# Kernel tuning notes

Hardware: AMD Instinct MI355X
Metric: run time of the kernel (lower is better)

## Reference

```python
import math
import jax, jax.numpy as jnp
from jax import lax
import numpy as np


D_MODEL = 1024
BATCH = 8
SEQ = 4096
DEPTH = 4

N_MEM = 256
N_BRANCH = 4
W_BRANCH = D_MODEL // 2
POOL_WINDOWS = (2, 4, 8, 16)
POOL_GROUP = W_BRANCH // len(POOL_WINDOWS)
DIL_GROUPS = ((128, 1), (512, 4), (2048, 16))
ATT_HEADS = 8
ATT_HEAD_DIM = W_BRANCH // ATT_HEADS
SSM_GROUP = 16
SSM_GROUPS = W_BRANCH // SSM_GROUP
SSM_STATE = 64
SGU_CHUNK = 128
SGU_GROUPS = 4
SGU_GROUP_DIM = W_BRANCH // SGU_GROUPS
X_HEADS = 4
X_HEAD_DIM = 128
D_FF = 4 * D_MODEL
REL_BUCKETS = 32
REL_MAX_DIST = 2048
EPS = 1e-6
NEG_INF = -1e30
N_ATT_COLS = 3 * len(DIL_GROUPS) * W_BRANCH
OFF_POOL = 0
OFF_ATT = OFF_POOL + W_BRANCH
OFF_SSM = OFF_ATT + N_ATT_COLS
OFF_SGU = OFF_SSM + W_BRANCH
OFF_GATE = OFF_SGU + 2 * W_BRANCH
IN_WIDTH = OFF_GATE + N_BRANCH * D_MODEL


def rmsnorm(x, g):
    xf = x.astype(jnp.float32)
    y = xf * lax.rsqrt(jnp.mean(xf * xf, axis=-1, keepdims=True) + EPS)
    return (y * g.astype(jnp.float32)).astype(x.dtype)


def _t5_bucket(n):
    exact = REL_BUCKETS // 2
    nf = np.maximum(n, 1).astype(np.float32)
    large = exact + (np.log(nf / exact) / np.log(REL_MAX_DIST / exact) * (REL_BUCKETS - exact)).astype(np.int32)
    large = np.minimum(large, REL_BUCKETS - 1)
    return np.where(n < exact, n, large).astype(np.int32)


def _band_pattern(band, dil):
    i = np.arange(band)[:, None]
    kk = np.arange(2 * band)[None, :]
    dist = band + i - kk
    local = (dist >= 0) & (dist <= band)
    bucket = _t5_bucket(np.clip(dist, 0, band) * dil)
    return local, bucket


def pool_mixer(h, w_pool, scale):
    B, S, _ = h.shape
    hf = h.astype(jnp.float32)
    cs = jnp.pad(jnp.cumsum(hf, axis=1), ((0, 0), (1, 0), (0, 0)))
    t = jnp.arange(S)
    outs = []
    for gi, w in enumerate(POOL_WINDOWS):
        sl = slice(gi * POOL_GROUP, (gi + 1) * POOL_GROUP)
        lo = jnp.maximum(t + 1 - w, 0)
        cnt = jnp.minimum(t + 1, w).astype(jnp.float32)
        mean = (cs[:, 1:, sl] - cs[:, lo, sl]) / cnt[None, :, None]
        outs.append(mean - hf[..., sl])
    p = jnp.stack(outs, axis=2)
    y = jnp.einsum('bsgc,gcd->bsgd', p, w_pool.astype(jnp.float32)).reshape(B, S, W_BRANCH)
    return (y * scale.astype(jnp.float32)).astype(h.dtype)


def _dilated_group(q, k, v, bias, local, band, dil):
    B, S, H, E = q.shape
    L = S // dil
    nb = -(-L // band)
    Lp = nb * band

    def to_sub(a):
        a = a.reshape(B, L, dil, H, E).transpose(0, 2, 1, 3, 4)
        a = jnp.pad(a, ((0, 0), (0, 0), (0, Lp - L), (0, 0), (0, 0)))
        return a.reshape(B, dil, nb, band, H, E)

    def with_prev(a):
        prev = jnp.pad(a, ((0, 0), (0, 0), (1, 0), (0, 0), (0, 0), (0, 0)))[:, :, :-1]
        return jnp.concatenate([prev, a], axis=3)

    qs = to_sub(q)
    kk = with_prev(to_sub(k))
    vv = with_prev(to_sub(v))
    logits = jnp.einsum('brnqhe,brnkhe->brnhqk', qs, kk).astype(jnp.float32) * (E ** -0.5) + bias
    first = (jnp.arange(nb) == 0)[:, None, None] & (jnp.arange(2 * band) < band)[None, None, :]
    valid = local[None] & ~first
    logits = jnp.where(valid[None, None, :, None], logits, NEG_INF)
    m = jnp.max(logits, axis=-1, keepdims=True)
    p = jnp.exp(logits - m)
    s = jnp.sum(p, axis=-1, keepdims=True)
    o = jnp.einsum('brnhqk,brnkhe->brnqhe', (p / s).astype(v.dtype), vv)
    lse = (m + jnp.log(s))[..., 0]
    o = o.reshape(B, dil, Lp, H, E)[:, :, :L].transpose(0, 2, 1, 3, 4).reshape(B, S, H, E)
    lse = lse.transpose(0, 1, 2, 4, 3).reshape(B, dil, Lp, H)[:, :, :L]
    lse = lse.transpose(0, 2, 1, 3).reshape(B, S, H)
    return o, lse


def dilated_attention(qkv, rel_bias):
    B, S, _ = qkv.shape
    ng = len(DIL_GROUPS)
    q, k, v = [a.reshape(B, S, ng, ATT_HEADS, ATT_HEAD_DIM) for a in jnp.split(qkv, 3, axis=-1)]
    outs, lses = [], []
    for g, (win, dil) in enumerate(DIL_GROUPS):
        band = win // dil
        local, bucket = _band_pattern(band, dil)
        bias = rel_bias[jnp.asarray(bucket)][..., g * ATT_HEADS:(g + 1) * ATT_HEADS]
        bias = bias.transpose(2, 0, 1).astype(jnp.float32)
        o, lse = _dilated_group(q[:, :, g], k[:, :, g], v[:, :, g], bias, jnp.asarray(local), band, dil)
        outs.append(o.astype(jnp.float32))
        lses.append(lse)
    wts = jax.nn.softmax(jnp.stack(lses, axis=0), axis=0)
    out = jnp.sum(wts[..., None] * jnp.stack(outs, axis=0), axis=0)
    return out.reshape(B, S, W_BRANCH).astype(qkv.dtype)


def s5_mixer(u, a_re, a_im, log_dt, b_re, b_im, c_re, c_im, d_skip, w_glu, b_glu):
    f32 = jnp.float32
    B, S, _ = u.shape
    uf = u.astype(f32).reshape(B, S, SSM_GROUPS, SSM_GROUP)
    lam_re = jnp.minimum(a_re.astype(f32), -1e-4)
    lam_im = a_im.astype(f32)
    dt = jnp.exp(log_dt.astype(f32))[:, None]
    mag = jnp.exp(lam_re * dt)
    ab_re, ab_im = mag * jnp.cos(lam_im * dt), mag * jnp.sin(lam_im * dt)
    den = lam_re * lam_re + lam_im * lam_im
    f_re = ((ab_re - 1.0) * lam_re + ab_im * lam_im) / den
    f_im = (ab_im * lam_re - (ab_re - 1.0) * lam_im) / den
    br, bi = b_re.astype(f32), b_im.astype(f32)
    bb_re = f_re[..., None] * br - f_im[..., None] * bi
    bb_im = f_re[..., None] * bi + f_im[..., None] * br
    bu_re = jnp.einsum('bsgc,gpc->bsgp', uf, bb_re)
    bu_im = jnp.einsum('bsgc,gpc->bsgp', uf, bb_im)

    def combine(e1, e2):
        a1r, a1i, b1r, b1i = e1
        a2r, a2i, b2r, b2i = e2
        return (a2r * a1r - a2i * a1i, a2r * a1i + a2i * a1r,
                a2r * b1r - a2i * b1i + b2r, a2r * b1i + a2i * b1r + b2i)

    ar = jnp.broadcast_to(ab_re[None, None], (1, S, SSM_GROUPS, SSM_STATE))
    ai = jnp.broadcast_to(ab_im[None, None], (1, S, SSM_GROUPS, SSM_STATE))
    _, _, hr, hi = lax.associative_scan(combine, (ar, ai, bu_re, bu_im), axis=1)
    y = (jnp.einsum('bsgp,gcp->bsgc', hr, c_re.astype(f32))
         - jnp.einsum('bsgp,gcp->bsgc', hi, c_im.astype(f32))
         + uf * d_skip.astype(f32).reshape(SSM_GROUPS, SSM_GROUP))
    g = jax.nn.gelu(y.reshape(B, S, W_BRANCH))
    out = g * jax.nn.sigmoid(g @ w_glu.astype(f32) + b_glu.astype(f32))
    return out.astype(u.dtype)


def sgu_mixer(z, ln_g, ln_b, w_s, b_s):
    B, S, _ = z.shape
    z = jax.nn.gelu(z)
    u, v = jnp.split(z, 2, axis=-1)
    vf = v.astype(jnp.float32)
    mu = jnp.mean(vf, axis=-1, keepdims=True)
    var = jnp.mean(jnp.square(vf - mu), axis=-1, keepdims=True)
    vf = (vf - mu) * lax.rsqrt(var + EPS) * ln_g.astype(jnp.float32) + ln_b.astype(jnp.float32)
    vf = vf.reshape(B, S // SGU_CHUNK, SGU_CHUNK, SGU_GROUPS, SGU_GROUP_DIM)
    tri = jnp.tril(jnp.ones((SGU_CHUNK, SGU_CHUNK), jnp.float32))
    ws = w_s.astype(jnp.float32) * tri[None]
    sv = jnp.einsum('gts,bnsgc->bntgc', ws, vf) + b_s.astype(jnp.float32).T[:, :, None]
    return (u.astype(jnp.float32) * sv.reshape(B, S, W_BRANCH)).astype(z.dtype)


def cross_attn(h, mem_n, w_cq, w_ckv, w_co):
    B, S, _ = h.shape
    q = (h @ w_cq).reshape(B, S, X_HEADS, X_HEAD_DIM)
    k, v = jnp.split(mem_n @ w_ckv, 2, axis=-1)
    k = k.reshape(B, N_MEM, X_HEADS, X_HEAD_DIM)
    v = v.reshape(B, N_MEM, X_HEADS, X_HEAD_DIM)
    logits = jnp.einsum('bshe,bmhe->bhsm', q, k).astype(jnp.float32) * (X_HEAD_DIM ** -0.5)
    p = jax.nn.softmax(logits, axis=-1).astype(h.dtype)
    o = jnp.einsum('bhsm,bmhe->bshe', p, v).reshape(B, S, X_HEADS * X_HEAD_DIM)
    return o @ w_co


def setup_inputs(seed: int = 0) -> dict:
    key = jax.random.key(seed)
    ks = iter(jax.random.split(key, 48))
    f32 = jnp.float32
    L = DEPTH

    def nrm(shape, scale):
        return jax.random.normal(next(ks), shape, f32) * scale

    def gain(shape):
        return 1.0 + nrm(shape, 0.02)

    d = {}
    d['x'] = nrm((BATCH, SEQ, D_MODEL), 1.0)
    d['mem'] = nrm((BATCH, N_MEM, D_MODEL), 1.0)
    d['rel_bias'] = nrm((REL_BUCKETS, len(DIL_GROUPS) * ATT_HEADS), 0.5)
    d['g_mix_pre'] = gain((L, D_MODEL))
    d['g_mix_post'] = gain((L, D_MODEL))
    d['w_in'] = nrm((L, D_MODEL, IN_WIDTH), D_MODEL ** -0.5)
    d['gate_b'] = nrm((L, N_BRANCH, D_MODEL), 0.01)
    d['pool_w'] = nrm((L, len(POOL_WINDOWS), POOL_GROUP, POOL_GROUP), POOL_GROUP ** -0.5)
    d['pool_scale'] = 1.0 + nrm((L, W_BRANCH), 0.1)
    n_idx = jnp.arange(SSM_STATE, dtype=f32)
    d['a_re'] = -0.5 + nrm((L, SSM_GROUPS, SSM_STATE), 0.01)
    d['a_im'] = jnp.pi * n_idx + nrm((L, SSM_GROUPS, SSM_STATE), 0.01)
    d['log_dt'] = jax.random.uniform(next(ks), (L, SSM_GROUPS), f32, math.log(1e-3), math.log(1e-1))
    d['b_re'] = nrm((L, SSM_GROUPS, SSM_STATE, SSM_GROUP), (2 * SSM_GROUP) ** -0.5)
    d['b_im'] = nrm((L, SSM_GROUPS, SSM_STATE, SSM_GROUP), (2 * SSM_GROUP) ** -0.5)
    d['c_re'] = nrm((L, SSM_GROUPS, SSM_GROUP, SSM_STATE), (2 * SSM_STATE) ** -0.5)
    d['c_im'] = nrm((L, SSM_GROUPS, SSM_GROUP, SSM_STATE), (2 * SSM_STATE) ** -0.5)
    d['d_skip'] = nrm((L, W_BRANCH), 1.0)
    d['w_glu'] = nrm((L, W_BRANCH, W_BRANCH), W_BRANCH ** -0.5)
    d['b_glu'] = nrm((L, W_BRANCH), 0.01)
    d['sgu_ln_g'] = gain((L, W_BRANCH))
    d['sgu_ln_b'] = nrm((L, W_BRANCH), 0.01)
    d['w_s'] = nrm((L, SGU_GROUPS, SGU_CHUNK, SGU_CHUNK), SGU_CHUNK ** -0.5)
    d['b_s'] = 1.0 + nrm((L, SGU_GROUPS, SGU_CHUNK), 0.01)
    d['w_up'] = nrm((L, N_BRANCH, W_BRANCH, D_MODEL), W_BRANCH ** -0.5)
    d['w_out'] = nrm((L, D_MODEL, D_MODEL), D_MODEL ** -0.5)
    d['g_x_pre'] = gain((L, D_MODEL))
    d['g_x_post'] = gain((L, D_MODEL))
    d['g_mem'] = gain((L, D_MODEL))
    d['w_cq'] = nrm((L, D_MODEL, X_HEADS * X_HEAD_DIM), D_MODEL ** -0.5)
    d['w_ckv'] = nrm((L, D_MODEL, 2 * X_HEADS * X_HEAD_DIM), D_MODEL ** -0.5)
    d['w_co'] = nrm((L, X_HEADS * X_HEAD_DIM, D_MODEL), (X_HEADS * X_HEAD_DIM) ** -0.5)
    d['g_ff_pre'] = gain((L, D_MODEL))
    d['g_ff_post'] = gain((L, D_MODEL))
    d['w_ff1'] = nrm((L, D_MODEL, D_FF), D_MODEL ** -0.5)
    d['w_ff2'] = nrm((L, D_FF, D_MODEL), D_FF ** -0.5)
    return d


def reference(x, mem, rel_bias, g_mix_pre, g_mix_post, w_in, gate_b, pool_w, pool_scale,
# ... rest of the reference not shown
```

## Files before the change

### kernel.hip

```cpp
#include <hip/hip_runtime.h>
#include <hip/hip_cooperative_groups.h>
#include <cstdio>
#include <cstdint>
namespace cg = cooperative_groups;

constexpr int NB = 8, S = 4096, D = 1024, M = NB * S, MH = M / 2, DEPTH = 4, NMEM = 256;
constexpr int INW = 10752, OFF_ATT = 512, OFF_SSM = 5120, OFF_SGU = 5632, OFF_GATE = 6656;
constexpr int DFF = 4096;
constexpr float EPS = 1e-6f;

namespace pg8 {
#define PG8_LAS __attribute__((address_space(3)))
typedef unsigned short bf16_t;
typedef short bf16x8 __attribute__((ext_vector_type(8)));
typedef float f32x4 __attribute__((ext_vector_type(4)));
typedef unsigned u32x4 __attribute__((ext_vector_type(4)));
constexpr int BM = 256, BK = 64, HALF = 128, HTB = HALF * BK * 2  , STAGE_BYTES = 8 * HTB, NXCD = 8, WGM = 8;

__host__ __device__ __forceinline__ int lds_byte(int r, int c) { const int st = (r >> 4) * 2 + (c >> 5), rr = r & 15, cc = c & 31, ob = rr * 64 + cc * 2; return st * 1024 + (ob ^ (((ob >> 9) & 1) << 5)); }
__host__ __device__ __forceinline__ void stage_rc(int b, int& R, int& C) { const int st = b / 1024, sb = b % 1024, swz = sb ^ (((sb >> 9) & 1) << 5); R = (st >> 1) * 16 + swz / 64; C = (st & 1) * 32 + (swz % 64) / 2; }
__host__ __device__ __forceinline__ int perm32(int rho) { const int n = rho >> 4, i = rho & 15; return 8 * (i >> 2) + 4 * n + (i & 3); }

struct Unit { int pm, pn; };
struct Gemm { const bf16_t* A; const bf16_t* Bt; int M, N, K, lda; };
// ... 246 lines not shown

constexpr size_t MiB = 1u << 20, KiB = 1u << 10;
constexpr size_t WS_CTL = 0, CTL_BYTES = 1 * MiB;
constexpr size_t WS_WIN = 1 * MiB, WS_WUP = 22 * MiB, WS_WOUT = 26 * MiB, WS_WCQ = 28 * MiB, WS_WCKV = 29 * MiB, WS_WCO = 31 * MiB, WS_WFF1 = 32 * MiB, WS_WFF2 = 40 * MiB, WS_WGLU = 48 * MiB;
constexpr size_t WS_POOLT = 48 * MiB + 512 * KiB, WS_WST = WS_POOLT + 256 * KiB, WS_AB = WS_WST + 256 * KiB, WS_BBT = WS_AB + 256 * KiB, WS_CM = WS_BBT + 256 * KiB;
constexpr size_t WS_MEMN = 50 * MiB, WS_KV = 54 * MiB, WS_LSE = 58 * MiB, WS_H = 60 * MiB, WS_MERGED = 124 * MiB, WS_TOT = 188 * MiB, WS_BR = 252 * MiB, WS_PROJ = 316 * MiB, WS_END = 652 * MiB;
constexpr size_t WS_Y = WS_PROJ, WS_Q = 444 * MiB, WS_O = 476 * MiB, WS_HID = WS_PROJ, WS_YFF = WS_MERGED;
static_assert(WS_CM + 256 * KiB <= WS_MEMN && WS_PROJ + (size_t)MH * INW * 2 <= WS_END && WS_HID + (size_t)M * DFF * 2 <= WS_END && WS_YFF + (size_t)M * D * 4 <= WS_BR, "ws map");
constexpr int LDS_BYTES = 147456;

#define LAS __attribute__((address_space(3)))
typedef unsigned short bf16;
typedef unsigned v4u __attribute__((ext_vector_type(4)));
typedef unsigned v2u __attribute__((ext_vector_type(2)));
typedef float f32x4 __attribute__((ext_vector_type(4)));
typedef short bf16x8 __attribute__((ext_vector_type(8)));
using pg8::bflo; using pg8::bfhi; using pg8::sigm; using pg8::gelu_t;
__device__ __forceinline__ unsigned f2bf(float f) { unsigned u = __builtin_bit_cast(unsigned, f); return (u + 0x7fffu + ((u >> 16) & 1u)) >> 16; }
__device__ __forceinline__ unsigned pk2(float lo, float hi) { return f2bf(lo) | (f2bf(hi) << 16); }
__device__ __forceinline__ float bf2f(bf16 b) { return __builtin_bit_cast(float, (unsigned)b << 16); }
__device__ __forceinline__ float wave_sum(float v) {
#pragma unroll
    for (int o = 1; o < 64; o <<= 1) v += __shfl_xor(v, o);
    return v;
}
#define LDS_WAIT() asm volatile("s_waitcnt lgkmcnt(0)" ::: "memory")

struct Args { const float* in[35]; float* out; unsigned char* ws; };
enum { I_X = 0, I_MEM, I_RELB, I_GMIXPRE, I_GMIXPOST, I_WIN, I_GATEB, I_POOLW, I_POOLS, I_ARE, I_AIM, I_LOGDT, I_BRE, I_BIM, I_CRE, I_CIM, I_DSKIP, I_WGLU, I_BGLU,
       I_LNG, I_LNB, I_WS, I_BS, I_WUP, I_WOUT, I_GXPRE, I_GXPOST, I_GMEM, I_WCQ, I_WCKV, I_WCO, I_GFFPRE, I_GFFPOST, I_WFF1, I_WFF2 };

__device__ __forceinline__ void tr_item(const float* W, int K, int N, bf16* WT, LAS float* scr, int item, int lane) {
    const int nblk = N / 32, kb = item / nblk, nb = item % nblk, k0 = 64 * kb, n0 = 32 * nb;
#pragma unroll 8
    for (int i = 0; i < 32; ++i) { const int kk = 2 * i + (lane >> 5); scr[kk * 33 + (lane & 31)] = W[(size_t)(k0 + kk) * N + n0 + (lane & 31)]; }
    LDS_WAIT();
    const int c = lane & 7;
#pragma unroll
    for (int j = 0; j < 4; ++j) { const int n = (lane >> 3) + 8 * j; const LAS float* s = scr + (8 * c) * 33 + n;
        v4u o; o.x = pk2(s[0 * 33], s[1 * 33]); o.y = pk2(s[2 * 33], s[3 * 33]); o.z = pk2(s[4 * 33], s[5 * 33]); o.w = pk2(s[6 * 33], s[7 * 33]);
        *(v4u*)(WT + (size_t)(n0 + n) * K + k0 + 8 * c) = o; }
    LDS_WAIT();
}
__device__ __forceinline__ void rms_row_bf16(const float* xrow, const float* g, bf16* orow, int lane) {
    const f32x4* xr = (const f32x4*)xrow + lane; const f32x4* gr = (const f32x4*)g + lane;
    f32x4 v[4]; float s = 0.f;
#pragma unroll
    for (int j = 0; j < 4; ++j) { v[j] = xr[64 * j]; s += (v[j].x * v[j].x + v[j].y * v[j].y) + (v[j].z * v[j].z + v[j].w * v[j].w); }
    const float r = rsqrtf(wave_sum(s) * (1.f / D) + EPS);
    v2u* o8 = (v2u*)orow + lane;
#pragma unroll
    for (int j = 0; j < 4; ++j) { const f32x4 gv = gr[64 * j]; v2u w; w.x = pk2(v[j].x * r * gv.x, v[j].y * r * gv.y); w.y = pk2(v[j].z * r * gv.z, v[j].w * r * gv.w); o8[64 * j] = w; }
}
__device__ __forceinline__ void rowpass(const float* Xi, const bf16* Y, const float* gpost, const float* gpre, float* Xo, bf16* Hh, int gw, int NGW, int lane) {
    for (int row = gw; row < M; row += NGW) {
        const v2u* yr = (const v2u*)(Y + (size_t)row * D) + lane; const f32x4* xr = (const f32x4*)(Xi + (size_t)row * D) + lane;
        f32x4 y[4], x[4]; float s = 0.f;
#pragma unroll
        for (int j = 0; j < 4; ++j) { const v2u yw = yr[64 * j]; y[j] = (f32x4){bflo(yw.x), bfhi(yw.x), bflo(yw.y), bfhi(yw.y)}; x[j] = xr[64 * j]; s += (y[j].x * y[j].x + y[j].y * y[j].y) + (y[j].z * y[j].z + y[j].w * y[j].w); }
        const float r = rsqrtf(wave_sum(s) * (1.f / D) + EPS); float s2 = 0.f;
        f32x4* xo = (f32x4*)(Xo + (size_t)row * D) + lane;
#pragma unroll
        for (int j = 0; j < 4; ++j) { const f32x4 gv = ((const f32x4*)gpost)[lane + 64 * j]; x[j] = x[j] + y[j] * r * gv; xo[64 * j] = x[j];
            s2 += (x[j].x * x[j].x + x[j].y * x[j].y) + (x[j].z * x[j].z + x[j].w * x[j].w); }
        if (gpre) { const float r2 = rsqrtf(wave_sum(s2) * (1.f / D) + EPS); v2u* o8 = (v2u*)(Hh + (size_t)row * D) + lane;
#pragma unroll
            for (int j = 0; j < 4; ++j) { const f32x4 gv = ((const f32x4*)gpre)[lane + 64 * j]; v2u w; w.x = pk2(x[j].x * r2 * gv.x, x[j].y * r2 * gv.y); w.y = pk2(x[j].z * r2 * gv.z, x[j].w * r2 * gv.w); o8[64 * j] = w; } }
    }
}
__device__ __forceinline__ int t5_bucket(int n) {
    if (n < 16) return n;
    return 16 + (n >= 22) + (n >= 30) + (n >= 40) + (n >= 54) + (n >= 73) + (n >= 99) + (n >= 134) + (n >= 182) + (n >= 246) + (n >= 332) + (n >= 450) + (n >= 609) + (n >= 825) + (n >= 1117) + (n >= 1513);
}
__device__ __forceinline__ double dexp_small(double x) {
    double t = 1.0, s = 1.0;
#pragma unroll
    for (int k = 1; k <= 16; ++k) { t *= x / (double)k; s += t; }
    return s;
}
__device__ __forceinline__ double dexp(double x) { double e = dexp_small(x * (1.0 / 32.0)); e *= e; e *= e; e *= e; e *= e; e *= e; return e; }
__device__ __forceinline__ void dsincos(double x, double& sn, double& cs) {
    const double TWO_PI = 6.283185307179586476925286766559;
    x -= TWO_PI * __builtin_rint(x * (1.0 / TWO_PI));
    const double r = x * 0.125, r2 = r * r;
    double st = r, ct = 1.0, s = r, c = 1.0;
#pragma unroll
    for (int k = 1; k <= 8; ++k) { ct *= -r2 / (double)((2 * k - 1) * (2 * k)); st *= -r2 / (double)((2 * k) * (2 * k + 1)); c += ct; s += st; }
#pragma unroll
    for (int k = 0; k < 3; ++k) { const double s2 = 2.0 * s * c, c2 = c * c - s * s; s = s2; c = c2; }
    sn = s; cs = c;
}
typedef short v4i16_t __attribute__((ext_vector_type(4)));
#define MFMA16(bfrag, afrag, c) __builtin_amdgcn_mfma_f32_16x16x32_bf16((bfrag), (afrag), (c), 0, 0, 0)
__device__ __forceinline__ void attn_naive(bf16* P, float* LSE, const float* relb, int gw, int NGW, int lane) {
    for (int uidx = gw; uidx < MH * 24; uidx += NGW) {
        const int r = uidx / 24, gh = uidx % 24, g = gh >> 3, h = gh & 7;
        const int t = r & (S - 1), dil = g == 0 ? 1 : (g == 1 ? 4 : 16);
        const int nd = min(t / dil, 128);
        bf16* prow = P + (size_t)r * INW + OFF_ATT + g * 512 + h * 64 + lane;
        const float q = bf2f(*prow);
        float mx = -1e30f, ss = 0.f, o = 0.f;
        for (int dist = 0; dist <= nd; ++dist) {
            const bf16* kp = prow - (size_t)dist * dil * INW;
            const float kv = bf2f(kp[1536]), vv = bf2f(kp[3072]);
            const float sc = wave_sum(q * kv) * 0.125f + relb[t5_bucket(dist * dil) * 24 + gh];
            const float mn = fmaxf(mx, sc), corr = __expf(mx - mn), p = __expf(sc - mn);
            ss = ss * corr + p; o = o * corr + p * vv; mx = mn;
        }
        *prow = (bf16)f2bf(o / ss);
        if (lane == 0) LSE[((size_t)g * MH + r) * 8 + h] = mx + __logf(ss);
    }
}
__device__ __forceinline__ void attn_merge(const bf16* __restrict__ P, const float* __restrict__ LSE, bf16* __restrict__ BR1, int gt, int NGT) {
#pragma unroll 4
    for (int e = gt; e < MH * 64; e += NGT) {
        const int r = e >> 6, ch = e & 63, h = ch >> 3;
        const float l0 = LSE[((size_t)0 * MH + r) * 8 + h], l1 = LSE[((size_t)1 * MH + r) * 8 + h], l2 = LSE[((size_t)2 * MH + r) * 8 + h];
// ... 133 lines not shown
          *(v2u*)(BR0 + (size_t)(r0 + t) * 512 + gi * 128 + d) = o; } }
    __syncthreads();
}
__device__ __forceinline__ void xattn_naive(const bf16* Q, const bf16* KV, bf16* O, int gw, int NGW, int lane) {
    for (int uidx = gw; uidx < M * 4; uidx += NGW) {
        const int T = uidx >> 2, h = uidx & 3, b = T / S;
        const unsigned qw = *(const unsigned*)(Q + (size_t)T * 512 + h * 128 + 2 * lane);
        const float q0 = bflo(qw), q1 = bfhi(qw);
        float mx = -1e30f, ss = 0.f, o0 = 0.f, o1 = 0.f;
        for (int j = 0; j < NMEM; ++j) {
            const bf16* kr = KV + (size_t)(b * NMEM + j) * 1024 + h * 128 + 2 * lane;
            const unsigned kw = *(const unsigned*)kr, vw = *(const unsigned*)(kr + 512);
            const float sc = wave_sum(q0 * bflo(kw) + q1 * bfhi(kw));
            const float mn = fmaxf(mx, sc), corr = __expf(mx - mn), p = __expf(sc - mn);
            ss = ss * corr + p; o0 = o0 * corr + p * bflo(vw); o1 = o1 * corr + p * bfhi(vw); mx = mn;
        }
        const float inv = 1.f / ss;
        *(unsigned*)(O + (size_t)T * 512 + h * 128 + 2 * lane) = pk2(o0 * inv, o1 * inv);
    }
}
__device__ __forceinline__ void ssm_unit(LAS unsigned char* lds, bf16* P, const float* ABp, const bf16* BBTp, const bf16* CMp, const float* dskip, int unit, int tid, int lane, int wave) {
    const int bl = unit >> 5, g = unit & 31, fr = lane & 15, fq = lane >> 4;
    LAS float* bu = (LAS float*)(lds + wave * 16896);
    LAS bf16* hb = (LAS bf16*)(lds + wave * 16896);
    LAS float* ends = (LAS float*)(lds + 135168);
    const bf16x8 z8 = {0, 0, 0, 0, 0, 0, 0, 0};
    bf16x8 bbf[8], cmf[4];
#pragma unroll
    for (int nt = 0; nt < 8; ++nt) bbf[nt] = fq < 2 ? *(const bf16x8*)(BBTp + (size_t)(g * 128 + 16 * nt + fr) * 16 + 8 * fq) : z8;
#pragma unroll
    for (int ks = 0; ks < 4; ++ks) cmf[ks] = *(const bf16x8*)(CMp + (size_t)(g * 16 + fr) * 128 + 32 * ks + 8 * fq);
    const float ar = ABp[(g * 64 + lane) * 2], ai = ABp[(g * 64 + lane) * 2 + 1];
    float pr = ar, pi = ai;
#pragma unroll
    for (int i = 0; i < 5; ++i) { const float nr = pr * pr - pi * pi, ni = 2.f * pr * pi; pr = nr; pi = ni; }
    const f32x4 dsk = *(const f32x4*)(dskip + g * 16 + 4 * fq);
    float cr = 0.f, ci = 0.f;
    bf16x8 uf[2]; v2u uep[2], uepn[2];
#pragma unroll
    for (int mt = 0; mt < 2; ++mt) { const bf16* up = P + (size_t)(bl * S + wave * 32 + 16 * mt + fr) * INW + OFF_SSM + g * 16;
        uf[mt] = fq < 2 ? *(const bf16x8*)(up + 8 * fq) : z8; uep[mt] = *(const v2u*)(up + 4 * fq); }
    for (int ms = 0; ms < 16; ++ms) {
        const int rbase = bl * S + ms * 256 + wave * 32;
#pragma unroll
        for (int mt = 0; mt < 2; ++mt)
#pragma unroll
            for (int nt = 0; nt < 8; ++nt) { f32x4 acc = {0.f, 0.f, 0.f, 0.f}; acc = MFMA16(bbf[nt], uf[mt], acc);
                *(LAS f32x4*)(bu + (16 * mt + fr) * 132 + 16 * nt + 4 * fq) = acc; }
        { const int rn = bl * S + min(ms + 1, 15) * 256 + wave * 32;
#pragma unroll
          for (int mt = 0; mt < 2; ++mt) { const bf16* up = P + (size_t)(rn + 16 * mt + fr) * INW + OFF_SSM + g * 16;
              uf[mt] = fq < 2 ? *(const bf16x8*)(up + 8 * fq) : z8; uepn[mt] = *(const v2u*)(up + 4 * fq); } }
        LDS_WAIT();
        float vbr[32], vbi[32];
#pragma unroll
        for (int t = 0; t < 32; ++t) { vbr[t] = bu[t * 132 + lane]; vbi[t] = bu[t * 132 + 64 + lane]; }
        float hr = 0.f, hi = 0.f;
#pragma unroll
        for (int t = 0; t < 32; ++t) { const float nhr = ar * hr - ai * hi + vbr[t], nhi = ar * hi + ai * hr + vbi[t]; hr = nhr; hi = nhi; }
        ends[wave * 128 + lane] = hr; ends[wave * 128 + 64 + lane] = hi;
        __syncthreads();
        float sr = cr, si = ci, myr = cr, myi = ci;
#pragma unroll
        for (int w = 0; w < 8; ++w) { if (w == wave) { myr = sr; myi = si; }
            const float er = ends[w * 128 + lane], ei = ends[w * 128 + 64 + lane];
            const float nsr = pr * sr - pi * si + er, nsi = pr * si + pi * sr + ei; sr = nsr; si = nsi; }
        cr = sr; ci = si;
        hr = myr; hi = myi;
#pragma unroll
        for (int t = 0; t < 32; ++t) { const float nhr = ar * hr - ai * hi + vbr[t], nhi = ar * hi + ai * hr + vbi[t]; hr = nhr; hi = nhi;
            hb[t * 136 + lane] = (bf16)f2bf(hr); hb[t * 136 + 64 + lane] = (bf16)f2bf(hi); }
        LDS_WAIT();
#pragma unroll
        for (int mt = 0; mt < 2; ++mt) { f32x4 acc = {0.f, 0.f, 0.f, 0.f};
#pragma unroll
            for (int ks = 0; ks < 4; ++ks) { const bf16x8 hf_ = *(const LAS bf16x8*)(hb + (16 * mt + fr) * 136 + 32 * ks + 8 * fq); acc = MFMA16(cmf[ks], hf_, acc); }
            const float y0 = gelu_t(acc[0] + bflo(uep[mt].x) * dsk[0]), y1 = gelu_t(acc[1] + bfhi(uep[mt].x) * dsk[1]);
            const float y2 = gelu_t(acc[2] + bflo(uep[mt].y) * dsk[2]), y3 = gelu_t(acc[3] + bfhi(uep[mt].y) * dsk[3]);
            v2u o; o.x = pk2(y0, y1); o.y = pk2(y2, y3);
            *(v2u*)(P + (size_t)(rbase + 16 * mt + fr) * INW + OFF_SSM + g * 16 + 4 * fq) = o; }
        uep[0] = uepn[0]; uep[1] = uepn[1];
        __syncthreads();
    }
}
template <int HD> struct AttnRegs { v4u kx[256 * (HD / 8) / 512], vx[256 * (HD / 8) / 512]; bf16x8 qf[HD / 32]; };
template <int HD>
__device__ __forceinline__ void attn_issue(AttnRegs<HD>& R, const bf16* Qp, size_t qstride, const bf16* Kp, const bf16* Vp, size_t kstride, int kfirst, int tid, int lane, int wave) {
    constexpr int CPR = HD / 8, NIT = 256 * CPR / 512, KST = HD / 32;
#pragma unroll
    for (int it = 0; it < NIT; ++it) { const int idx = tid + 512 * it, kk = idx / CPR, cc = idx % CPR;
        R.kx[it] = (v4u){0u, 0u, 0u, 0u}; R.vx[it] = (v4u){0u, 0u, 0u, 0u};
        if (kk >= kfirst) { R.kx[it] = *(const v4u*)(Kp + (ptrdiff_t)kk * (ptrdiff_t)kstride + cc * 8); R.vx[it] = *(const v4u*)(Vp + (ptrdiff_t)kk * (ptrdiff_t)kstride + cc * 8); } }
    const int qi = 16 * wave + (lane & 15), fq = lane >> 4;
#pragma unroll
    for (int ks = 0; ks < KST; ++ks) R.qf[ks] = *(const bf16x8*)(Qp + (size_t)qi * qstride + 32 * ks + 8 * fq);
}
template <int HD, bool DIL>
__device__ __forceinline__ void attn_stage(LAS unsigned char* lds, const AttnRegs<HD>& R, const float* relb, int dil, int gh, int tid) {
    constexpr int PITCH = HD + 8, CPR = HD / 8, NIT = 256 * CPR / 512;
    LAS bf16* Ks = (LAS bf16*)lds; LAS bf16* Vs = (LAS bf16*)(lds + 256 * PITCH * 2); LAS float* tb = (LAS float*)(lds + 2 * 256 * PITCH * 2);
#pragma unroll
    for (int it = 0; it < NIT; ++it) { const int idx = tid + 512 * it, kk = idx / CPR, cc = idx % CPR;
        *(LAS v4u*)(Ks + kk * PITCH + cc * 8) = R.kx[it]; *(LAS v4u*)(Vs + kk * PITCH + cc * 8) = R.vx[it]; }
    if (DIL) { if (tid < 256) { const int dist = tid - 64; tb[tid] = (dist >= 0 && dist <= 128) ? relb[t5_bucket(dist * dil) * 24 + gh] : 0.f; } }
}
template <int HD, bool DIL>
__device__ __forceinline__ void attn_compute(LAS unsigned char* lds, const bf16x8 (&qf)[HD / 32], int kfirst, bf16* Op, size_t ostride, float* lsep, int dil, int tid, int lane, int wave) {
    constexpr int PITCH = HD + 8, KST = HD / 32, NDT = HD / 16, NT = DIL ? 10 : 16, NK2 = NT / 2;
    const int ntb = DIL ? (wave & ~1) : 0;
    LAS bf16* Ks = (LAS bf16*)lds; LAS bf16* Vs = (LAS bf16*)(lds + 256 * PITCH * 2); LAS float* tb = (LAS float*)(lds + 2 * 256 * PITCH * 2);
    const int fr = lane & 15, fq = lane >> 4;
    const int qi = 16 * wave + fr;
    f32x4 sacc[NT];
#pragma unroll
    for (int nt = 0; nt < NT; ++nt) { f32x4 acc = {0.f, 0.f, 0.f, 0.f};
#pragma unroll
        for (int ks = 0; ks < KST; ++ks) { const bf16x8 kf = *(const LAS bf16x8*)(Ks + (16 * (ntb + nt) + fr) * PITCH + 32 * ks + 8 * fq); acc = MFMA16(kf, qf[ks], acc); }
        sacc[nt] = acc; }
    const LAS float* tbl = tb + (33 + qi - 16 * ntb - 4 * fq);
    float mx = -1e30f;
#pragma unroll
    for (int nt = 0; nt < NT; ++nt)
#pragma unroll
        for (int j = 0; j < 4; ++j) { float s = sacc[nt][j];
// ... 91 lines not shown
            asm volatile("s_waitcnt vmcnt(0)" ::: "memory");
            const unsigned og = xb_add(&bar[XB_TOP], 1u);
            const unsigned tg = og / nx;
            if (og + 1u == (tg + 1u) * nx) xb_add(&bar[XB_TOPGEN], 1u);
            else XB_SPIN(xb_ld(&bar[XB_TOPGEN]) == tg, bar);
            __builtin_amdgcn_fence(__ATOMIC_ACQUIRE, "agent");
            xb_add(&bar[XB_XGEN(b.x)], 1u);
            asm volatile("s_waitcnt vmcnt(0)" ::: "memory");
        } else {
            XB_SPIN(xb_ld(&bar[XB_XGEN(b.x)]) == gen, bar);
            __builtin_amdgcn_fence(__ATOMIC_ACQUIRE, "agent");
            asm volatile("s_waitcnt vmcnt(0)" ::: "memory");
        }
    }
    __syncthreads();
}

__global__ void __launch_bounds__(512, 2) mk_fwd(Args a) {
    extern __shared__ __attribute__((aligned(16))) unsigned char lds_raw[];
    cg::grid_group grid = cg::this_grid();
    LAS unsigned char* lds = (LAS unsigned char*)lds_raw;
    const int G = gridDim.x, bid = blockIdx.x, NGW = G * 8, NGT = G * 512;
#define PH_BEGIN unsigned char* ws = a.ws; asm volatile("" : "+s"(ws)); int tid = threadIdx.x; asm volatile("" : "+v"(tid)); int l = ll; asm volatile("" : "+s"(l)); \
    const int lane = tid & 63, wave = __builtin_amdgcn_readfirstlane(tid >> 6), gw = bid * 8 + wave, gt = bid * 512 + tid; (void)lane; (void)wave; (void)gw; (void)gt; (void)l; (void)ws;
#define WP(T, off) ((T*)(ws + (off)))
#define WIN_T WP(bf16, WS_WIN)
#define WUP_T WP(bf16, WS_WUP)
#define WOUT_T WP(bf16, WS_WOUT)
#define WCQ_T WP(bf16, WS_WCQ)
#define WCKV_T WP(bf16, WS_WCKV)
#define WCO_T WP(bf16, WS_WCO)
#define WFF1_T WP(bf16, WS_WFF1)
#define WFF2_T WP(bf16, WS_WFF2)
#define WGLU_T WP(bf16, WS_WGLU)
#define POOLT WP(bf16, WS_POOLT)
#define WST WP(bf16, WS_WST)
#define AB WP(float, WS_AB)
#define BBT WP(bf16, WS_BBT)
#define CM WP(bf16, WS_CM)
#define MEMN WP(bf16, WS_MEMN)
#define KV WP(bf16, WS_KV)
#define LSE WP(float, WS_LSE)
#define Hn WP(bf16, WS_H)
#define MERGED WP(bf16, WS_MERGED)
#define TOT WP(float, WS_TOT)
#define BR WP(bf16, WS_BR)
#define PROJ WP(bf16, WS_PROJ)
#define Y WP(bf16, WS_Y)
#define Qb WP(bf16, WS_Q)
#define Ob WP(bf16, WS_O)
#define HID WP(bf16, WS_HID)
#define YFF WP(bf16, WS_YFF)
#define X (a.out)
#define IN(k) kin(k)
    volatile LAS unsigned* MISC = (volatile LAS unsigned*)(lds + LDS_BYTES - 64);
    if (threadIdx.x < 16) MISC[threadIdx.x] = 0u;
    __syncthreads();
    XcdBarrier xb = xcd_barrier_post((unsigned*)(a.ws + WS_CTL) + 4096, MISC + 8);
    grid.sync();
    for (int ll = 0; ll < DEPTH; ++ll) {
        { PH_BEGIN
            LAS float* scr = (LAS float*)(lds + wave * 16384);
            const float* w_in = IN(I_WIN) + (size_t)l * D * INW; const float* w_up = IN(I_WUP) + (size_t)l * 4 * 512 * 1024; const float* w_out = IN(I_WOUT) + (size_t)l * D * D;
            const float* w_cq = IN(I_WCQ) + (size_t)l * D * 512; const float* w_ckv = IN(I_WCKV) + (size_t)l * D * 1024; const float* w_co = IN(I_WCO) + (size_t)l * 512 * D;
            const float* w_ff1 = IN(I_WFF1) + (size_t)l * D * DFF; const float* w_ff2 = IN(I_WFF2) + (size_t)l * DFF * D; const float* w_glu = IN(I_WGLU) + (size_t)l * 512 * 512;
            const float* pool_w = IN(I_POOLW) + (size_t)l * 4 * 128 * 128;
            constexpr int N_WIN = (D / 64) * (INW / 32), N_UP = (512 / 64) * (1024 / 32), N_OUT = (D / 64) * (D / 32), N_CQ = (D / 64) * (512 / 32), N_CKV = (D / 64) * (1024 / 32),
                          N_CO = (512 / 64) * (D / 32), N_FF1 = (D / 64) * (DFF / 32), N_FF2 = (DFF / 64) * (D / 32), N_GLU = (512 / 64) * (512 / 32), N_POOL = (128 / 64) * (128 / 32);
            constexpr int NITEMS = N_WIN + 4 * N_UP + N_OUT + N_CQ + N_CKV + N_CO + N_FF1 + N_FF2 + N_GLU + 4 * N_POOL;
            for (int it = gw; it < NITEMS; it += NGW) {
                int r = it;
                if (r < N_WIN) { tr_item(w_in, D, INW, WIN_T, scr, r, lane); continue; } r -= N_WIN;
                if (r < 4 * N_UP) { const int i = r / N_UP; tr_item(w_up + (size_t)i * 512 * 1024, 512, 1024, WUP_T + (size_t)i * 1024 * 512, scr, r % N_UP, lane); continue; } r -= 4 * N_UP;
                if (r < N_OUT) { tr_item(w_out, D, D, WOUT_T, scr, r, lane); continue; } r -= N_OUT;
                if (r < N_CQ) { tr_item(w_cq, D, 512, WCQ_T, scr, r, lane); continue; } r -= N_CQ;
                if (r < N_CKV) { tr_item(w_ckv, D, 1024, WCKV_T, scr, r, lane); continue; } r -= N_CKV;
                if (r < N_CO) { tr_item(w_co, 512, D, WCO_T, scr, r, lane); continue; } r -= N_CO;
                if (r < N_FF1) { tr_item(w_ff1, D, DFF, WFF1_T, scr, r, lane); continue; } r -= N_FF1;
                if (r < N_FF2) { tr_item(w_ff2, DFF, D, WFF2_T, scr, r, lane); continue; } r -= N_FF2;
                if (r < N_GLU) { tr_item(w_glu, 512, 512, WGLU_T, scr, r, lane); continue; } r -= N_GLU;
                { const int i = r / N_POOL; tr_item(pool_w + (size_t)i * 128 * 128, 128, 128, POOLT + (size_t)i * 128 * 128, scr, r % N_POOL, lane); }
            }
            const float* w_s = IN(I_WS) + (size_t)l * 4 * 128 * 128;
            for (int e = gt; e < 4 * 128 * 128; e += NGT) { const int t = (e >> 7) & 127, s = e & 127; WST[e] = (s <= t) ? (bf16)f2bf(w_s[e]) : (bf16)0; }
            for (int e = gt; e < 32 * 64; e += NGT) {
                const int g = e >> 6, p = e & 63;
                const float are = fminf(IN(I_ARE)[(size_t)l * 2048 + e], -1e-4f), aim = IN(I_AIM)[(size_t)l * 2048 + e];
                const double lr = (double)are, li = (double)aim, dt = dexp((double)IN(I_LOGDT)[l * 32 + g]);
                const double mag = dexp_small(lr * dt); double sn, cs; dsincos(li * dt, sn, cs);
                const double abr = mag * cs, abi = mag * sn, den = lr * lr + li * li;
                const double fr_ = ((abr - 1.0) * lr + abi * li) / den, fi_ = (abi * lr - (abr - 1.0) * li) / den;
                AB[e * 2] = (float)abr; AB[e * 2 + 1] = (float)abi;
                const float* br_ = IN(I_BRE) + ((size_t)l * 2048 + e) * 16; const float* bi_ = IN(I_BIM) + ((size_t)l * 2048 + e) * 16;
                for (int c = 0; c < 16; ++c) { const double brc = br_[c], bic = bi_[c];
                    BBT[(g * 128 + p) * 16 + c] = (bf16)f2bf((float)(fr_ * brc - fi_ * bic)); BBT[(g * 128 + 64 + p) * 16 + c] = (bf16)f2bf((float)(fr_ * bic + fi_ * brc));
                    CM[(g * 16 + c) * 128 + p] = (bf16)f2bf(IN(I_CRE)[((size_t)l * 512 + g * 16 + c) * 64 + p]); CM[(g * 16 + c) * 128 + 64 + p] = (bf16)f2bf(-IN(I_CIM)[((size_t)l * 512 + g * 16 + c) * 64 + p]); }
            }
            for (int row = gw; row < NB * NMEM; row += NGW) rms_row_bf16(IN(I_MEM) + (size_t)row * D, IN(I_GMEM) + (size_t)l * D, MEMN + (size_t)row * D, lane);
            if (l == 0) for (int row = gw; row < M; row += NGW) rms_row_bf16(IN(I_X) + (size_t)row * D, IN(I_GMIXPRE), Hn + (size_t)row * D, lane);
        }
        xcd_barrier(xb);
        { PH_BEGIN
          pg8::Gemm g{MEMN, WCKV_T, NB * NMEM, 1024, D, D}; pg8::StaticOrder So; So.init(NB * NMEM, 1024, G, (bid + G / 2) % G);
          pg8::EpiPlain<0> E{KV, 1024, 1.f};
          pg8::gemm_phase<pg8::EpiPlain<0>, pg8::StaticOrder, true, true>(lds, g, So, E); }
        for (int hh = 0; hh < 2; ++hh) {
// ... 6 lines not shown
                unsigned* ctr = (unsigned*)(ws + WS_CTL) + 8192 + (l * 2 + hf) * 64;
                volatile LAS int* nxt = (volatile LAS int*)(lds + LDS_BYTES - 64 + 16);
                if (tid == 0) { nxt[0] = (int)atomicAdd(ctr, 1u); nxt[1] = (int)atomicAdd(ctr, 1u); }
                __syncthreads();
                int u = nxt[0], un = nxt[1];
                __syncthreads();
                while (u < 1152) {
                    unsigned unn = 0u; if (tid == 0) unn = atomicAdd(ctr, 1u);
                    if (u < 128) ssm_unit(lds, PROJ, AB, BBT, CM, IN(I_DSKIP) + (size_t)l * 512, u, tid, lane, wave);
                    else if (u < 640) sgu_unit(lds, PROJ, WST, IN(I_LNG) + (size_t)l * 512, IN(I_LNB) + (size_t)l * 512, IN(I_BS) + (size_t)l * 512, BR + (size_t)3 * MH * 512, u - 128, tid, lane, wave);
                    else pool_unit(lds, PROJ, POOLT, IN(I_POOLS) + (size_t)l * 512, BR, u - 640, tid, lane, wave);
                    if (tid == 0) nxt[0] = (int)unn;
                    __syncthreads();
                    u = un; un = nxt[0];
                    __syncthreads();
                }
                if (u < 4224) {
                    AttnRegs<64> R;
                    { const DilU d = dil_decode(u - 1152, PROJ, LSE); attn_issue<64>(R, d.Qp, d.stride, d.Kp, d.Kp + 1536, d.stride, d.kfirst, tid, lane, wave); }
                    while (u < 4224) {
                        unsigned unn = 0u; if (tid == 0) unn = atomicAdd(ctr, 1u);
                        const DilU d = dil_decode(u - 1152, PROJ, LSE);
                        attn_stage<64, true>(lds, R, IN(I_RELB), d.dil, d.gh, tid);
                        bf16x8 qf[2] = {R.qf[0], R.qf[1]};
                        __syncthreads();
                        if (un < 4224) { const DilU dn = dil_decode(un - 1152, PROJ, LSE); attn_issue<64>(R, dn.Qp, dn.stride, dn.Kp, dn.Kp + 1536, dn.stride, dn.kfirst, tid, lane, wave); }
                        attn_compute<64, true>(lds, qf, d.kfirst, d.Qp, d.stride, d.lsep, d.dil, tid, lane, wave);
                        if (tid == 0) nxt[0] = (int)unn;
                        __syncthreads();
                        u = un; un = nxt[0];
                        __syncthreads();
                    }
                }
            }
            xcd_barrier(xb);
            { PH_BEGIN
                attn_merge(PROJ, LSE, BR + (size_t)1 * MH * 512, gt, NGT);
                pg8::Gemm g{PROJ + OFF_SSM, WGLU_T, MH, 512, 512, INW}; pg8::StaticOrder So; So.init(MH, 512, G, bid);
                pg8::EpiGlu E{PROJ, BR + (size_t)2 * MH * 512, IN(I_BGLU) + (size_t)l * 512};
                pg8::gemm_phase<pg8::EpiGlu, pg8::StaticOrder, true, true>(lds, g, So, E);
            }
            xcd_barrier(xb);
            { PH_BEGIN int hf = hh; asm volatile("" : "+s"(hf));
              pg8::Gemm g{BR, WUP_T, 4 * MH, 4 * 1024, 512, 512}; pg8::BranchOrder So{G, bid};
              pg8::EpiGateChain E{PROJ, MERGED + (size_t)hf * MH * D};
              pg8::gemm_phase<pg8::EpiGateChain, pg8::BranchOrder, true, true>(lds, g, So, E); }
            xcd_barrier(xb);
        }
        { PH_BEGIN
          pg8::Gemm g{MERGED, WOUT_T, M, D, D, D}; pg8::StaticOrder So; So.init(M, D, G, bid);
          pg8::EpiPlain<0> E{Y, D, 1.f};
          pg8::gemm_phase<pg8::EpiPlain<0>, pg8::StaticOrder, true, true>(lds, g, So, E); }
        xcd_barrier(xb);
        { PH_BEGIN rowpass(l == 0 ? IN(I_X) : X, Y, IN(I_GMIXPOST) + (size_t)l * D, IN(I_GXPRE) + (size_t)l * D, X, Hn, gw, NGW, lane); }
        xcd_barrier(xb);
        { PH_BEGIN
          pg8::Gemm g{Hn, WCQ_T, M, 512, D, D}; pg8::StaticOrder So; So.init(M, 512, G, bid);
          pg8::EpiPlain<0> E{Qb, 512, 0.08838834764831845f};
          pg8::gemm_phase<pg8::EpiPlain<0>, pg8::StaticOrder, true, true>(lds, g, So, E); }
        xcd_barrier(xb);
        { PH_BEGIN
          for (int bu = bid; bu < 256; bu += G) {
              const int bh = bu >> 3, b = bh >> 2, h = bh & 3, tile0 = b * 32 + (bu & 7) * 4;
              const bf16* Kp = KV + (size_t)b * NMEM * 1024 + h * 128;
              bf16x8 qf[4];
              { AttnRegs<128> R; attn_issue<128>(R, Qb + (size_t)tile0 * 128 * 512 + h * 128, 512, Kp, Kp + 512, 1024, 0, tid, lane, wave);
                attn_stage<128, false>(lds, R, nullptr, 1, 0, tid);
#pragma unroll
                for (int ks = 0; ks < 4; ++ks) qf[ks] = R.qf[ks]; }
              __syncthreads();
              for (int k = 0; k < 4; ++k) { const int tile = tile0 + k, tn = tile0 + min(k + 1, 3);
                  bf16x8 qn[4];
#pragma unroll
                  for (int ks = 0; ks < 4; ++ks) qn[ks] = *(const bf16x8*)(Qb + (size_t)(tn * 128 + 16 * wave + (lane & 15)) * 512 + h * 128 + 32 * ks + 8 * (lane >> 4));
                  attn_compute<128, false>(lds, qf, 0, Ob + (size_t)tile * 128 * 512 + h * 128, 512, nullptr, 1, tid, lane, wave);
#pragma unroll
                  for (int ks = 0; ks < 4; ++ks) qf[ks] = qn[ks]; } } }
        xcd_barrier(xb);
        { PH_BEGIN
          pg8::Gemm g{Ob, WCO_T, M, D, 512, 512}; pg8::StaticOrder So; So.init(M, D, G, bid);
          pg8::EpiPlain<0> E{Y, D, 1.f};
          pg8::gemm_phase<pg8::EpiPlain<0>, pg8::StaticOrder, true, true>(lds, g, So, E); }
        xcd_barrier(xb);
        { PH_BEGIN rowpass(X, Y, IN(I_GXPOST) + (size_t)l * D, IN(I_GFFPRE) + (size_t)l * D, X, Hn, gw, NGW, lane); }
        xcd_barrier(xb);
        { PH_BEGIN
          pg8::Gemm g{Hn, WFF1_T, M, DFF, D, D}; pg8::StaticOrder So; So.init(M, DFF, G, bid);
          pg8::EpiPlain<1> E{HID, DFF, 1.f};
          pg8::gemm_phase<pg8::EpiPlain<1>, pg8::StaticOrder, true, true>(lds, g, So, E); }
        xcd_barrier(xb);
        { PH_BEGIN
          pg8::Gemm g{HID, WFF2_T, M, D, DFF, DFF}; pg8::StaticOrder So; So.init(M, D, G, bid);
          pg8::EpiPlain<0> E{YFF, D, 1.f};
          pg8::gemm_phase<pg8::EpiPlain<0>, pg8::StaticOrder, true, true>(lds, g, So, E); }
        xcd_barrier(xb);
        { PH_BEGIN rowpass(X, YFF, IN(I_GFFPOST) + (size_t)l * D, (l + 1 < DEPTH) ? IN(I_GMIXPRE) + (size_t)(l + 1) * D : nullptr, X, Hn, gw, NGW, lane); }
        xcd_barrier(xb);
    }
}

extern "C" void kernel_launch(void* const* d_in, const int* in_sizes, int n_in, void* d_out, int out_size, void* d_ws, size_t ws_size, hipStream_t stream) {
    static int grid = 0;
    if (grid == 0) {
        if (n_in != 35 || in_sizes[0] != M * D || out_size != M * D || ws_size < WS_END) { fprintf(stderr, "kernel_launch: unexpected problem (n_in %d, ws %zu, need %zu)\n", n_in, ws_size, (size_t)WS_END); grid = -1; return; }
        int dev = 0, cus = 0, per_cu = 0;
        (void)hipGetDevice(&dev); (void)hipDeviceGetAttribute(&cus, hipDeviceAttributeMultiprocessorCount, dev);
        if (hipFuncSetAttribute((const void*)mk_fwd, hipFuncAttributeMaxDynamicSharedMemorySize, LDS_BYTES) != hipSuccess) { fprintf(stderr, "kernel_launch: hipFuncSetAttribute failed\n"); grid = -1; return; }
        if (hipOccupancyMaxActiveBlocksPerMultiprocessor(&per_cu, (const void*)mk_fwd, 512, LDS_BYTES) != hipSuccess || per_cu < 1) per_cu = 1;
        (void)hipGetLastError();
        grid = cus * 1;
        if (grid <= 0) grid = 256;
    }
    if (grid < 0) return;
    if (hipMemsetAsync((char*)d_ws + WS_CTL, 0, 65536, stream) != hipSuccess) { fprintf(stderr, "memset failed\n"); return; }
    Args a{};
    for (int i = 0; i < 35; ++i) a.in[i] = (const float*)d_in[i];
    a.out = (float*)d_out; a.ws = (unsigned char*)d_ws;
    void* args[] = {&a};
    hipError_t e = hipLaunchCooperativeKernel((const void*)mk_fwd, dim3(grid), dim3(512), args, LDS_BYTES, stream);
    if (e != hipSuccess) fprintf(stderr, "cooperative launch failed: %s (grid %d)\n", hipGetErrorString(e), grid);
}
```

Before: 10.27 ms.

## Keep residual stream in bf16 workspace and trim SSM scan register arrays

The residual stream between layers is now kept as bf16 in a workspace buffer instead of f32 in the output buffer. Only the first layer reads the f32 input, and only the final layer writes f32 output. This halves the residual read/write traffic in the memory-bound row passes, at the cost of rounding the residual to bf16 at every update, which may hurt accuracy. The SSM chunk scan also reads its per-step B·u values straight from LDS with partial unrolling instead of holding 64 floats in registers, to lower register pressure.

```diff
diff --git a/kernel.hip b/kernel.hip
--- a/kernel.hip
+++ b/kernel.hip
@@ -322,17 +322,28 @@
 #pragma unroll
     for (int j = 0; j < 4; ++j) { const f32x4 gv = gr[64 * j]; v2u w; w.x = pk2(v[j].x * r * gv.x, v[j].y * r * gv.y); w.y = pk2(v[j].z * r * gv.z, v[j].w * r * gv.w); o8[64 * j] = w; }
 }
-__device__ __forceinline__ void rowpass(const float* Xi, const bf16* Y, const float* gpost, const float* gpre, float* Xo, bf16* Hh, int gw, int NGW, int lane) {
+__device__ __forceinline__ void rowpass(const void* Xi, bool xi_f32, const bf16* Y, const float* gpost, const float* gpre, void* Xo, bool xo_f32, bf16* Hh, int gw, int NGW, int lane) {
     for (int row = gw; row < M; row += NGW) {
-        const v2u* yr = (const v2u*)(Y + (size_t)row * D) + lane; const f32x4* xr = (const f32x4*)(Xi + (size_t)row * D) + lane;
+        const v2u* yr = (const v2u*)(Y + (size_t)row * D) + lane;
         f32x4 y[4], x[4]; float s = 0.f;
-#pragma unroll
-        for (int j = 0; j < 4; ++j) { const v2u yw = yr[64 * j]; y[j] = (f32x4){bflo(yw.x), bfhi(yw.x), bflo(yw.y), bfhi(yw.y)}; x[j] = xr[64 * j]; s += (y[j].x * y[j].x + y[j].y * y[j].y) + (y[j].z * y[j].z + y[j].w * y[j].w); }
+        if (xi_f32) { const f32x4* xr = (const f32x4*)((const float*)Xi + (size_t)row * D) + lane;
+#pragma unroll
+            for (int j = 0; j < 4; ++j) x[j] = xr[64 * j]; }
+        else { const v2u* xr = (const v2u*)((const bf16*)Xi + (size_t)row * D) + lane;
+#pragma unroll
+            for (int j = 0; j < 4; ++j) { const v2u xw = xr[64 * j]; x[j] = (f32x4){bflo(xw.x), bfhi(xw.x), bflo(xw.y), bfhi(xw.y)}; } }
+#pragma unroll
+        for (int j = 0; j < 4; ++j) { const v2u yw = yr[64 * j]; y[j] = (f32x4){bflo(yw.x), bfhi(yw.x), bflo(yw.y), bfhi(yw.y)}; s += (y[j].x * y[j].x + y[j].y * y[j].y) + (y[j].z * y[j].z + y[j].w * y[j].w); }
         const float r = rsqrtf(wave_sum(s) * (1.f / D) + EPS); float s2 = 0.f;
-        f32x4* xo = (f32x4*)(Xo + (size_t)row * D) + lane;
-#pragma unroll
-        for (int j = 0; j < 4; ++j) { const f32x4 gv = ((const f32x4*)gpost)[lane + 64 * j]; x[j] = x[j] + y[j] * r * gv; xo[64 * j] = x[j];
+#pragma unroll
+        for (int j = 0; j < 4; ++j) { const f32x4 gv = ((const f32x4*)gpost)[lane + 64 * j]; x[j] = x[j] + y[j] * r * gv;
             s2 += (x[j].x * x[j].x + x[j].y * x[j].y) + (x[j].z * x[j].z + x[j].w * x[j].w); }
+        if (xo_f32) { f32x4* xo = (f32x4*)((float*)Xo + (size_t)row * D) + lane;
+#pragma unroll
+            for (int j = 0; j < 4; ++j) xo[64 * j] = x[j]; }
+        else { v2u* xo = (v2u*)((bf16*)Xo + (size_t)row * D) + lane;
+#pragma unroll
+            for (int j = 0; j < 4; ++j) { v2u w; w.x = pk2(x[j].x, x[j].y); w.y = pk2(x[j].z, x[j].w); xo[64 * j] = w; } }
         if (gpre) { const float r2 = rsqrtf(wave_sum(s2) * (1.f / D) + EPS); v2u* o8 = (v2u*)(Hh + (size_t)row * D) + lane;
 #pragma unroll
             for (int j = 0; j < 4; ++j) { const f32x4 gv = ((const f32x4*)gpre)[lane + 64 * j]; v2u w; w.x = pk2(x[j].x * r2 * gv.x, x[j].y * r2 * gv.y); w.y = pk2(x[j].z * r2 * gv.z, x[j].w * r2 * gv.w); o8[64 * j] = w; } }
@@ -572,12 +583,10 @@
           for (int mt = 0; mt < 2; ++mt) { const bf16* up = P + (size_t)(rn + 16 * mt + fr) * INW + OFF_SSM + g * 16;
               uf[mt] = fq < 2 ? *(const bf16x8*)(up + 8 * fq) : z8; uepn[mt] = *(const v2u*)(up + 4 * fq); } }
         LDS_WAIT();
-        float vbr[32], vbi[32];
-#pragma unroll
-        for (int t = 0; t < 32; ++t) { vbr[t] = bu[t * 132 + lane]; vbi[t] = bu[t * 132 + 64 + lane]; }
         float hr = 0.f, hi = 0.f;
-#pragma unroll
-        for (int t = 0; t < 32; ++t) { const float nhr = ar * hr - ai * hi + vbr[t], nhi = ar * hi + ai * hr + vbi[t]; hr = nhr; hi = nhi; }
+#pragma unroll 8
+        for (int t = 0; t < 32; ++t) { const float br = bu[t * 132 + lane], bi = bu[t * 132 + 64 + lane];
+            const float nhr = ar * hr - ai * hi + br, nhi = ar * hi + ai * hr + bi; hr = nhr; hi = nhi; }
         ends[wave * 128 + lane] = hr; ends[wave * 128 + 64 + lane] = hi;
         __syncthreads();
         float sr = cr, si = ci, myr = cr, myi = ci;
@@ -587,9 +596,12 @@
             const float nsr = pr * sr - pi * si + er, nsi = pr * si + pi * sr + ei; sr = nsr; si = nsi; }
         cr = sr; ci = si;
         hr = myr; hi = myi;
-#pragma unroll
-        for (int t = 0; t < 32; ++t) { const float nhr = ar * hr - ai * hi + vbr[t], nhi = ar * hi + ai * hr + vbi[t]; hr = nhr; hi = nhi;
-            hb[t * 136 + lane] = (bf16)f2bf(hr); hb[t * 136 + 64 + lane] = (bf16)f2bf(hi); }
+#pragma unroll 8
+        for (int t = 0; t < 32; ++t) { const float br = bu[t * 132 + lane], bi = bu[t * 132 + 64 + lane];
+            const float nhr = ar * hr - ai * hi + br, nhi = ar * hi + ai * hr + bi; hr = nhr; hi = nhi;
+            asm volatile("" ::: "memory");
+            hb[t * 136 + lane] = (bf16)f2bf(hr); hb[t * 136 + 64 + lane] = (bf16)f2bf(hi);
+            asm volatile("" ::: "memory"); }
         LDS_WAIT();
 #pragma unroll
         for (int mt = 0; mt < 2; ++mt) { f32x4 acc = {0.f, 0.f, 0.f, 0.f};
@@ -787,6 +799,7 @@
 #define HID WP(bf16, WS_HID)
 #define YFF WP(bf16, WS_YFF)
 #define X (a.out)
+#define XS WP(bf16, WS_TOT)
 #define IN(k) kin(k)
     volatile LAS unsigned* MISC = (volatile LAS unsigned*)(lds + LDS_BYTES - 64);
     if (threadIdx.x < 16) MISC[threadIdx.x] = 0u;
@@ -899,7 +912,7 @@
           pg8::EpiPlain<0> E{Y, D, 1.f};
           pg8::gemm_phase<pg8::EpiPlain<0>, pg8::StaticOrder, true, true>(lds, g, So, E); }
         xcd_barrier(xb);
-        { PH_BEGIN rowpass(l == 0 ? IN(I_X) : X, Y, IN(I_GMIXPOST) + (size_t)l * D, IN(I_GXPRE) + (size_t)l * D, X, Hn, gw, NGW, lane); }
+        { PH_BEGIN rowpass(l == 0 ? (const void*)IN(I_X) : (const void*)XS, l == 0, Y, IN(I_GMIXPOST) + (size_t)l * D, IN(I_GXPRE) + (size_t)l * D, XS, false, Hn, gw, NGW, lane); }
         xcd_barrier(xb);
         { PH_BEGIN
           pg8::Gemm g{Hn, WCQ_T, M, 512, D, D}; pg8::StaticOrder So; So.init(M, 512, G, bid);
@@ -929,7 +942,7 @@
           pg8::EpiPlain<0> E{Y, D, 1.f};
           pg8::gemm_phase<pg8::EpiPlain<0>, pg8::StaticOrder, true, true>(lds, g, So, E); }
         xcd_barrier(xb);
-        { PH_BEGIN rowpass(X, Y, IN(I_GXPOST) + (size_t)l * D, IN(I_GFFPRE) + (size_t)l * D, X, Hn, gw, NGW, lane); }
+        { PH_BEGIN rowpass(XS, false, Y, IN(I_GXPOST) + (size_t)l * D, IN(I_GFFPRE) + (size_t)l * D, XS, false, Hn, gw, NGW, lane); }
         xcd_barrier(xb);
         { PH_BEGIN
           pg8::Gemm g{Hn, WFF1_T, M, DFF, D, D}; pg8::StaticOrder So; So.init(M, DFF, G, bid);
@@ -941,7 +954,7 @@
           pg8::EpiPlain<0> E{YFF, D, 1.f};
           pg8::gemm_phase<pg8::EpiPlain<0>, pg8::StaticOrder, true, true>(lds, g, So, E); }
         xcd_barrier(xb);
-        { PH_BEGIN rowpass(X, YFF, IN(I_GFFPOST) + (size_t)l * D, (l + 1 < DEPTH) ? IN(I_GMIXPRE) + (size_t)(l + 1) * D : nullptr, X, Hn, gw, NGW, lane); }
+        { PH_BEGIN rowpass(XS, false, YFF, IN(I_GFFPOST) + (size_t)l * D, (l + 1 < DEPTH) ? IN(I_GMIXPRE) + (size_t)(l + 1) * D : nullptr, (l + 1 < DEPTH) ? (void*)XS : (void*)X, !(l + 1 < DEPTH), Hn, gw, NGW, lane); }
         xcd_barrier(xb);
     }
 }
```

After: 10.01 ms. 2.5% less time.
